# Kernel optimization log

Measured on AMD Instinct MI355X. Metric: run time of the kernel, lower is better.

Reference implementation:

```python
import math
import jax
import jax.numpy as jnp
from jax import lax

D_MODEL = 1024
BATCH = 8
SEQ = 4096
DEPTH = 2

GRID_W = 64
CTX_LEN = 256
EPS = 1e-6
N_MOD = 9
FFN_HIDDEN = 2816

DA_HEADS = 4
DA_DH = 64
DA_DV = 2 * DA_DH
DA_WIDTH = DA_HEADS * DA_DV
Q_BLOCK = 128
ROPE_BASE = 10000.0
ROPE_PAIRS = DA_DH // 4

HY_WIDTH = 256
HY_ORDER = 2
HY_EMB = 33
HY_BANDS = (HY_EMB - 1) // 2
HY_FILTER_HIDDEN = 64
HY_FAST_DECAY = 0.3
HY_SLOW_DECAY = 1.5
HY_TARGET = 1e-2

SG_WIDTH = 256
SG_GROUPS = 4
SG_CHUNK = 128

N_BRANCH = 3
MIX_WIDTH = DA_WIDTH + HY_WIDTH + SG_WIDTH
HY_OFF = 3 * DA_WIDTH
SG_OFF = HY_OFF + (HY_ORDER + 1) * HY_WIDTH
IN_WIDTH = SG_OFF + 2 * SG_WIDTH


def rms_norm(x, gain):
    xf = x.astype(jnp.float32)
    y = xf * lax.rsqrt(jnp.mean(xf * xf, axis=-1, keepdims=True) + EPS)
    return (y * gain.astype(jnp.float32)).astype(x.dtype)


def layer_norm(x, gain, bias):
    xf = x.astype(jnp.float32)
    mu = jnp.mean(xf, axis=-1, keepdims=True)
    var = jnp.mean(jnp.square(xf - mu), axis=-1, keepdims=True)
    y = (xf - mu) * lax.rsqrt(var + EPS)
    return (y * gain.astype(jnp.float32) + bias.astype(jnp.float32)).astype(x.dtype)


def adaln_input(x, mod, i, gain):
    shift = mod[:, 3 * i][:, None]
    scale = mod[:, 3 * i + 1][:, None]
    return rms_norm(x, gain) * (1.0 + scale) + shift


def adaln_gate(mod, i):
    return mod[:, 3 * i + 2][:, None]


def macaron_ffn(xs, mod, i, gain, w_up, w_down):
    h = adaln_input(xs, mod, i, gain)
    a, b = jnp.split(h @ w_up, 2, axis=-1)
    return xs + 0.5 * adaln_gate(mod, i) * ((jax.nn.silu(a) * b) @ w_down)


def axial_rope_tables(n_tokens):
    rows = n_tokens // GRID_W
    row = jnp.repeat(jnp.arange(rows), GRID_W)
    col = jnp.tile(jnp.arange(GRID_W), rows)
    inv = ROPE_BASE ** (-jnp.arange(ROPE_PAIRS, dtype=jnp.float32) / ROPE_PAIRS)
    ang = jnp.stack([row, col], axis=-1).astype(jnp.float32)[:, :, None] * inv
    return jnp.cos(ang), jnp.sin(ang)


def apply_rope(x, cos, sin):
    shp = x.shape
    xr = x.reshape(shp[:-1] + (2, 2, ROPE_PAIRS))
    x1, x2 = xr[..., 0, :], xr[..., 1, :]
    c = cos[None, :, None, None].astype(x.dtype)
    s = sin[None, :, None, None].astype(x.dtype)
    out = jnp.stack([x1 * c - x2 * s, x1 * s + x2 * c], axis=-2)
    return out.reshape(shp)


def split_qkv(proj, qk_gain):
    b, n = proj.shape[:2]
    q = proj[..., :DA_WIDTH].reshape(b, n, DA_HEADS, 2, DA_DH)
    k = proj[..., DA_WIDTH:2 * DA_WIDTH].reshape(b, n, DA_HEADS, 2, DA_DH)
    v = proj[..., 2 * DA_WIDTH:3 * DA_WIDTH].reshape(b, n, DA_HEADS, DA_DV)
    return rms_norm(q, qk_gain[0]), rms_norm(k, qk_gain[1]), v


def diff_softmax_attend(q, k, v, lam):
    s = jnp.einsum('bqhcd,bkhcd->bhcqk', q, k).astype(jnp.float32) * (DA_DH ** -0.5)
    p = jax.nn.softmax(s, axis=-1)
    a = (p[:, :, 0] - lam * p[:, :, 1]).astype(v.dtype)
    return jnp.einsum('bhqk,bkhe->bqhe', a, v)


def diff_attention(pl, pc, cos, sin, qk_gain, lam_vecs, subln, layer_idx, with_ctx):
    lam_init = 0.8 - 0.6 * math.exp(-0.3 * layer_idx)
    lv = lam_vecs.astype(jnp.float32)
    lam = jnp.exp(jnp.sum(lv[0] * lv[1])) - jnp.exp(jnp.sum(lv[2] * lv[3])) + lam_init
    ql, kl, vl = split_qkv(pl, qk_gain)
    qc, kc, vc = split_qkv(pc, qk_gain)
    ql = apply_rope(ql, cos, sin)
    kl = apply_rope(kl, cos, sin)
    k_all = jnp.concatenate([kc, kl], axis=1)
    v_all = jnp.concatenate([vc, vl], axis=1)
    b, n = pl.shape[:2]
    nb = n // Q_BLOCK
    qb = ql.reshape(b, nb, Q_BLOCK, DA_HEADS, 2, DA_DH).swapaxes(0, 1)
    ol = lax.map(lambda qi: diff_softmax_attend(qi, k_all, v_all, lam), qb)
    ol = ol.swapaxes(0, 1).reshape(b, n, DA_HEADS, DA_DV)

    def head_out(o):
        return (rms_norm(o, subln) * (1.0 - lam_init)).reshape(o.shape[0], o.shape[1], DA_WIDTH)

    yl = head_out(ol)
    yc = head_out(diff_softmax_attend(qc, kc, vc, lam)) if with_ctx else None
    return yl, yc


def short_conv(u, w, b):
    up = jnp.pad(u, ((0, 0), (1, 1), (0, 0)))
    return up[:, :-2] * w[0] + up[:, 1:-1] * w[1] + up[:, 2:] * w[2] + b


def hyena_filters(n, w1, b1, w2, b2, freq, w3):
    f32 = jnp.float32
    t = jnp.linspace(0.0, 1.0, n, dtype=f32)[:, None]
    w = (2.0 * math.pi / n) * jnp.arange(n, dtype=f32)[:, None]
    bands = jnp.linspace(1e-4, HY_BANDS - 1, HY_BANDS, dtype=f32)
    z = jnp.concatenate([t, jnp.cos(bands * w), -jnp.sin(bands * w)], axis=-1)
    h = jnp.sin(freq * (z @ w1 + b1))
    h = jnp.sin(freq * (h @ w2 + b2))
    h = (h @ w3).astype(f32).reshape(n, 2, HY_ORDER, HY_WIDTH)
    max_decay = math.log(HY_TARGET) / HY_FAST_DECAY
    min_decay = math.log(HY_TARGET) / HY_SLOW_DECAY
    deltas = jnp.linspace(min_decay, max_decay, HY_ORDER * HY_WIDTH, dtype=f32).reshape(HY_ORDER, HY_WIDTH)
    h = h * jnp.exp(-t[:, :, None] * jnp.abs(deltas))[:, None]
    filt = jnp.concatenate([h[:, 0], jnp.zeros((1, HY_ORDER, HY_WIDTH), f32), jnp.flip(h[1:, 1], axis=0)], axis=0)
    return filt / jnp.sum(jnp.abs(filt), axis=0, keepdims=True)


def bidir_fftconv(u, filt, bias):
    n = u.shape[1]
    uf = jnp.fft.rfft(u.astype(jnp.float32), n=2 * n, axis=1)
    ff = jnp.fft.rfft(filt, n=2 * n, axis=0)
    y = jnp.fft.irfft(uf * ff[None], n=2 * n, axis=1)[:, :n]
    return (y + u.astype(jnp.float32) * bias).astype(u.dtype)


def hyena_branch(proj, conv_w, conv_b, filt_params, skip):
    n = proj.shape[1]
    u = short_conv(proj, conv_w, conv_b)
    v, x1, x2 = jnp.split(u, 3, axis=-1)
    filt = hyena_filters(n, *filt_params)
    z = x1 * bidir_fftconv(v, filt[:, 0], skip[0])
    return x2 * bidir_fftconv(z, filt[:, 1], skip[1])


def sgu_branch(proj, ln_g, ln_b, w_s, b_s):
    b, n = proj.shape[:2]
    u, v = jnp.split(jax.nn.gelu(proj, approximate=False), 2, axis=-1)
    v = layer_norm(v, ln_g, ln_b)
    v = v.reshape(b, n // SG_CHUNK, SG_CHUNK, SG_GROUPS, SG_WIDTH // SG_GROUPS)
    v = jnp.einsum('gij,bnjgc->bnigc', w_s, v) + jnp.transpose(b_s)[None, None, :, :, None]
    return u * v.reshape(b, n, SG_WIDTH)


def merge_branches(h, ya, yb, yc, gate_w, gate_b, w_br, w_o):
    ga, gb, gc = jnp.split(jax.nn.sigmoid(h @ gate_w + gate_b), N_BRANCH, axis=-1)
    m = (ga * (ya @ w_br[:DA_WIDTH])
         + gb * (yb @ w_br[DA_WIDTH:DA_WIDTH + HY_WIDTH])
         + gc * (yc @ w_br[DA_WIDTH + HY_WIDTH:]))
    return m @ w_o


def setup_inputs(seed: int = 0) -> dict:
    key = jax.random.key(seed)
    ks = iter(jax.random.split(key, 32))
    f32 = jnp.float32

    def nrm(shape, scale):
        return jax.random.normal(next(ks), shape, f32) * scale

    L = DEPTH
    return {
        'x': nrm((BATCH, SEQ, D_MODEL), 1.0),
        'c': nrm((BATCH, D_MODEL), 1.0),
        'ctx': nrm((BATCH, CTX_LEN, D_MODEL), 1.0),
        'c_ctx': nrm((D_MODEL,), 1.0),
        'ada_w': nrm((L, D_MODEL, N_MOD * D_MODEL), D_MODEL ** -0.5),
        'ada_b': nrm((L, N_MOD * D_MODEL), 0.02),
        'norm_g': 1.0 + nrm((L, 3, D_MODEL), 0.02),
        'ffn_up': nrm((L, 2, D_MODEL, 2 * FFN_HIDDEN), D_MODEL ** -0.5),
        'ffn_down': nrm((L, 2, FFN_HIDDEN, D_MODEL), FFN_HIDDEN ** -0.5),
        'w_in': nrm((L, D_MODEL, IN_WIDTH), D_MODEL ** -0.5),
        'da_qk_gain': 1.0 + nrm((L, 2, DA_DH), 0.02),
        'da_lambda': nrm((L, 4, DA_DH), 0.1),
        'da_subln': 1.0 + nrm((L, DA_DV), 0.02),
        'hy_conv_w': nrm((L, 3, (HY_ORDER + 1) * HY_WIDTH), 0.5),
        'hy_conv_b': nrm((L, (HY_ORDER + 1) * HY_WIDTH), 0.02),
        'hy_f_w1': nrm((L, HY_EMB, HY_FILTER_HIDDEN), HY_EMB ** -0.5),
        'hy_f_b1': nrm((L, HY_FILTER_HIDDEN), 0.1),
        'hy_f_w2': nrm((L, HY_FILTER_HIDDEN, HY_FILTER_HIDDEN), HY_FILTER_HIDDEN ** -0.5),
        'hy_f_b2': nrm((L, HY_FILTER_HIDDEN), 0.1),
        'hy_f_freq': 1.0 + nrm((L, HY_FILTER_HIDDEN), 0.05),
        'hy_f_w3': nrm((L, HY_FILTER_HIDDEN, 2 * HY_ORDER * HY_WIDTH), HY_FILTER_HIDDEN ** -0.5),
        'hy_skip': nrm((L, HY_ORDER, HY_WIDTH), 0.5),
        'sg_ln_g': 1.0 + nrm((L, SG_WIDTH), 0.02),
        'sg_ln_b': nrm((L, SG_WIDTH), 0.02),
        'sg_w': nrm((L, SG_GROUPS, SG_CHUNK, SG_CHUNK), SG_CHUNK ** -0.5),
        'sg_b': 1.0 + nrm((L, SG_GROUPS, SG_CHUNK), 0.02),
        'gate_w': nrm((L, D_MODEL, N_BRANCH * D_MODEL), D_MODEL ** -0.5),
        'gate_b': nrm((L, N_BRANCH * D_MODEL), 0.02),
        'w_br': nrm((L, MIX_WIDTH, D_MODEL), DA_WIDTH ** -0.5),
        'w_o': nrm((L, D_MODEL, D_MODEL), D_MODEL ** -0.5),
    }


def reference(x, c, ctx, c_ctx, ada_w, ada_b, norm_g, ffn_up, ffn_down, w_in, da_qk_gain, da_lambda, da_subln,
              hy_conv_w, hy_conv_b, hy_f_w1, hy_f_b1, hy_f_w2, hy_f_b2, hy_f_freq, hy_f_w3, hy_skip,
              sg_ln_g, sg_ln_b, sg_w, sg_b, gate_w, gate_b, w_br, w_o):
    cos, sin = axial_rope_tables(x.shape[1])
    s_lat = jax.nn.silu(c)
    s_ctx = jax.nn.silu(c_ctx)[None]
    xl, xc = x, ctx
    for l in range(DEPTH):
        last = l == DEPTH - 1
        mod_l = (s_lat @ ada_w[l] + ada_b[l]).reshape(-1, N_MOD, D_MODEL)
        mod_c = (s_ctx @ ada_w[l] + ada_b[l]).reshape(1, N_MOD, D_MODEL)

        xl = macaron_ffn(xl, mod_l, 0, norm_g[l, 0], ffn_up[l, 0], ffn_down[l, 0])
        xc = macaron_ffn(xc, mod_c, 0, norm_g[l, 0], ffn_up[l, 0], ffn_down[l, 0])

        hl = adaln_input(xl, mod_l, 1, norm_g[l, 1])
        hc = adaln_input(xc, mod_c, 1, norm_g[l, 1])
        pl = hl @ w_in[l]
        pc = hc @ w_in[l]
        filt_params = (hy_f_w1[l], hy_f_b1[l], hy_f_w2[l], hy_f_b2[l], hy_f_freq[l], hy_f_w3[l])
        ya_l, ya_c = diff_attention(pl, pc, cos, sin, da_qk_gain[l], da_lambda[l], da_subln[l], l, not last)
        yb_l = hyena_branch(pl[..., HY_OFF:SG_OFF], hy_conv_w[l], hy_conv_b[l], filt_params, hy_skip[l])
        yc_l = sgu_branch(pl[..., SG_OFF:], sg_ln_g[l], sg_ln_b[l], sg_w[l], sg_b[l])
        xl = xl + adaln_gate(mod_l, 1) * merge_branches(hl, ya_l, yb_l, yc_l, gate_w[l], gate_b[l], w_br[l], w_o[l])

        xl = macaron_ffn(xl, mod_l, 2, norm_g[l, 2], ffn_up[l, 1], ffn_down[l, 1])

        if not last:
# ... rest of the reference not shown
```

## Files before the change

kernel.hip:

```cpp
#include <hip/hip_runtime.h>
#include <hip/hip_cooperative_groups.h>
#include <cstdio>
namespace cg = cooperative_groups;

#define LAS __attribute__((address_space(3)))
typedef unsigned short bf16_t;
typedef short bf16x8 __attribute__((ext_vector_type(8)));
typedef float f32x2 __attribute__((ext_vector_type(2)));
typedef float f32x4 __attribute__((ext_vector_type(4)));
typedef float f32x16 __attribute__((ext_vector_type(16)));
typedef unsigned u32x2 __attribute__((ext_vector_type(2)));
typedef unsigned u32x4 __attribute__((ext_vector_type(4)));
typedef __bf16 bf16v2 __attribute__((ext_vector_type(2)));

constexpr int NT = 512;
#ifndef REP_ATT
#define REP_ATT 1
#endif
#ifndef REP_HY
#define REP_HY 1
#endif
#ifndef REP_AUX
#define REP_AUX 1
#endif
// ... 606 lines not shown
            if (i < nmod) { mod_item(p, smem, i); continue; }
            i -= nmod;
            if (i < nf) { filt_item(p, smem, l, 4096, i, (float*)(p.ws + O_FILT), (float*)(p.ws + O_L1P)); continue; }
            i -= nf;
            filt_item(p, smem, l, 256, i, (float*)(p.ws + O_FILTC), (float*)(p.ws + O_L1PC));
        }
        wconv_tiles(p, smem, l, nw);
    }
}

__device__ __forceinline__ void norm_phase(const Params& p, int l, int sub, int M, bool first, const bf16_t* xl) {
    const float* PART = (const float*)(p.ws + O_PART);
    const int tid = TID(), lane = tid & 63, wv = tid >> 6;
    const float* MOD = (const float*)(p.ws + O_MOD) + (size_t)l * 9 * 9216;
    const float* gn = p.norm_g + ((size_t)l * 3 + sub) * 1024;
    float* XC = (float*)(p.ws + O_XC);
    bf16_t* H = (bf16_t*)(p.ws + O_H);
    const int rstep = gridDim.x * 8;
    for (int rep = 0; rep < REP_NORM; ++rep)
    for (int r0 = blockIdx.x * 8 + wv; r0 < M; r0 += 4 * rstep) {
        f32x4 v[4][4]; float ss[4];
#pragma unroll
        for (int k = 0; k < 4; ++k) {
            const int r = r0 + k * rstep; ss[k] = 0.f;
            if (r >= M) { continue; }
            if (r >= TL) {
                const float* src = (first ? p.ctx : XC) + (size_t)(r - TL) * 1024;
#pragma unroll
                for (int i = 0; i < 4; ++i) { const size_t o = (size_t)(r - TL) * 1024 + i * 256 + lane * 4; v[k][i] = *(const f32x4*)(src + i * 256 + lane * 4);
                    if (!first) { v[k][i] += *(const f32x4*)(PART + o); v[k][i] += *(const f32x4*)(PART + 2048 * 1024 + o); v[k][i] += *(const f32x4*)(PART + 2 * 2048 * 1024 + o); v[k][i] += *(const f32x4*)(PART + 3 * 2048 * 1024 + o); } }
            } else if (first) {
                const float* src = p.x + (size_t)r * 1024;
#pragma unroll
                for (int i = 0; i < 4; ++i) v[k][i] = *(const f32x4*)(src + i * 256 + lane * 4);
            } else {
                const bf16_t* src = xl + (size_t)r * 1024;
#pragma unroll
                for (int i = 0; i < 4; ++i) { const u32x2 w = *(const u32x2*)(src + i * 256 + lane * 4); v[k][i] = (f32x4){bflo(w.x), bfhi(w.x), bflo(w.y), bfhi(w.y)}; }
            }
        }
#pragma unroll
        for (int k = 0; k < 4; ++k) {
            const int r = r0 + k * rstep;
            if (r >= M) continue;
            if (r >= TL) {
#pragma unroll
                for (int i = 0; i < 4; ++i) *(f32x4*)(XC + (size_t)(r - TL) * 1024 + i * 256 + lane * 4) = v[k][i];
            } else if (first) {
                bf16_t* dstx = (bf16_t*)p.out + (size_t)r * 1024;
#pragma unroll
                for (int i = 0; i < 4; ++i) { u32x2 w; w.x = pk2(v[k][i][0], v[k][i][1]); w.y = pk2(v[k][i][2], v[k][i][3]); *(u32x2*)(dstx + i * 256 + lane * 4) = w; v[k][i] = (f32x4){bflo(w.x), bfhi(w.x), bflo(w.y), bfhi(w.y)}; }
            }
            float s2 = 0.f;
#pragma unroll
            for (int i = 0; i < 4; ++i) s2 += v[k][i][0] * v[k][i][0] + v[k][i][1] * v[k][i][1] + v[k][i][2] * v[k][i][2] + v[k][i][3] * v[k][i][3];
            s2 = wave_sum(s2);
            const float rinv = rsqrtf(s2 * (1.0f / 1024.0f) + 1e-6f);
            const int mr = r < TL ? (r >> 12) : 8;
            const float* sh = MOD + (size_t)mr * 9216 + (3 * sub) * 1024;
            const float* sc = sh + 1024;
#pragma unroll
            for (int i = 0; i < 4; ++i) {
                const int c = i * 256 + lane * 4;
                const f32x4 g4 = *(const f32x4*)(gn + c), s4 = *(const f32x4*)(sc + c), h4 = *(const f32x4*)(sh + c);
                const f32x4 y = v[k][i] * rinv * g4 * (s4 + 1.0f) + h4;
                u32x2 w; w.x = pk2(y[0], y[1]); w.y = pk2(y[2], y[3]);
                *(u32x2*)(H + (size_t)r * 1024 + c) = w;
            }
        }
    }
}

#define ZI(i) ((i) + ((i) >> 4))
__device__ __forceinline__ f32x2 cmul(f32x2 a, f32x2 b) { return (f32x2){a.x * b.x - a.y * b.y, a.x * b.y + a.y * b.x}; }
__device__ __forceinline__ f32x2 cmulc(f32x2 a, f32x2 b) { return (f32x2){a.x * b.x + a.y * b.y, a.y * b.x - a.x * b.y}; }
__device__ __forceinline__ void dif8(f32x2 (&x)[8]) {
    const float C = 0.70710678118654752f;
    { f32x2 t;
      t = x[0] - x[4]; x[0] += x[4]; x[4] = t;
      t = x[1] - x[5]; x[1] += x[5]; x[5] = (f32x2){C * (t.x + t.y), C * (t.y - t.x)};
      t = x[2] - x[6]; x[2] += x[6]; x[6] = (f32x2){t.y, -t.x};
      t = x[3] - x[7]; x[3] += x[7]; x[7] = (f32x2){C * (t.y - t.x), -C * (t.x + t.y)}; }
#pragma unroll
    for (int b = 0; b < 8; b += 4) { f32x2 t;
      t = x[b] - x[b + 2]; x[b] += x[b + 2]; x[b + 2] = t;
      t = x[b + 1] - x[b + 3]; x[b + 1] += x[b + 3]; x[b + 3] = (f32x2){t.y, -t.x}; }
#pragma unroll
    for (int b = 0; b < 8; b += 2) { const f32x2 t = x[b] - x[b + 1]; x[b] += x[b + 1]; x[b + 1] = t; }
}
__device__ __forceinline__ void idif8(f32x2 (&x)[8]) {
    const float C = 0.70710678118654752f;
#pragma unroll
    for (int b = 0; b < 8; b += 2) { const f32x2 t = x[b] - x[b + 1]; x[b] += x[b + 1]; x[b + 1] = t; }
#pragma unroll
    for (int b = 0; b < 8; b += 4) { f32x2 v, u;
      v = x[b + 2]; u = x[b]; x[b] = u + v; x[b + 2] = u - v;
      v = (f32x2){-x[b + 3].y, x[b + 3].x}; u = x[b + 1]; x[b + 1] = u + v; x[b + 3] = u - v; }
    { f32x2 v, u, t;
      v = x[4]; u = x[0]; x[0] = u + v; x[4] = u - v;
      t = x[5]; v = (f32x2){C * (t.x - t.y), C * (t.x + t.y)}; u = x[1]; x[1] = u + v; x[5] = u - v;
      t = x[6]; v = (f32x2){-t.y, t.x}; u = x[2]; x[2] = u + v; x[6] = u - v;
      t = x[7]; v = (f32x2){-C * (t.x + t.y), C * (t.x - t.y)}; u = x[3]; x[3] = u + v; x[7] = u - v; }
}
__device__ __forceinline__ void twid8(f32x2 (&x)[8], int pidx, int L, bool conj) {
    const float rev = -(float)pidx / (float)L;
    const float s = __builtin_amdgcn_sinf(rev), c = __builtin_amdgcn_cosf(rev);
    const f32x2 w1 = {c, s}; const f32x2 w2 = cmul(w1, w1), w3 = cmul(w2, w1), w4 = cmul(w2, w2), w5 = cmul(w4, w1), w6 = cmul(w3, w3), w7 = cmul(w4, w3);
    if (!conj) { x[1] = cmul(x[1], w4); x[2] = cmul(x[2], w2); x[3] = cmul(x[3], w6); x[4] = cmul(x[4], w1); x[5] = cmul(x[5], w5); x[6] = cmul(x[6], w3); x[7] = cmul(x[7], w7); }
    else { x[1] = cmulc(x[1], w4); x[2] = cmulc(x[2], w2); x[3] = cmulc(x[3], w6); x[4] = cmulc(x[4], w1); x[5] = cmulc(x[5], w5); x[6] = cmulc(x[6], w3); x[7] = cmulc(x[7], w7); }
}
__device__ __forceinline__ void fft_fwd(f32x2* z) {
    const int tid = TID();
#pragma unroll 1
    for (int L = 8192; L >= 16; L >>= 3) {
        const int S = L >> 3;
#pragma unroll
        for (int qq = 0; qq < 2; ++qq) { const int q = tid + qq * NT;
            const int pidx = q & (S - 1), B = (q / S) * L + pidx;
            f32x2 x[8];
#pragma unroll
            for (int j = 0; j < 8; ++j) x[j] = z[ZI(B + j * S)];
            dif8(x); twid8(x, pidx, L, false);
#pragma unroll
            for (int j = 0; j < 8; ++j) z[ZI(B + j * S)] = x[j];
        }
        __syncthreads();
    }
#pragma unroll 4
    for (int q = tid; q < 4096; q += NT) { const f32x2 a = z[ZI(2 * q)], b = z[ZI(2 * q + 1)]; z[ZI(2 * q)] = a + b; z[ZI(2 * q + 1)] = a - b; }
    __syncthreads();
}
__device__ __forceinline__ void fft_inv(f32x2* z) {
    const int tid = TID();
#pragma unroll 4
    for (int q = tid; q < 4096; q += NT) { const f32x2 a = z[ZI(2 * q)], b = z[ZI(2 * q + 1)]; z[ZI(2 * q)] = a + b; z[ZI(2 * q + 1)] = a - b; }
    __syncthreads();
#pragma unroll 1
    for (int L = 16; L <= 8192; L <<= 3) {
        const int S = L >> 3;
#pragma unroll
        for (int qq = 0; qq < 2; ++qq) { const int q = tid + qq * NT;
            const int pidx = q & (S - 1), B = (q / S) * L + pidx;
            f32x2 x[8];
#pragma unroll
            for (int j = 0; j < 8; ++j) x[j] = z[ZI(B + j * S)];
            twid8(x, pidx, L, true); idif8(x);
#pragma unroll
            for (int j = 0; j < 8; ++j) z[ZI(B + j * S)] = x[j];
        }
        __syncthreads();
    }
}

__device__ __forceinline__ void filtfft_item(const Params& p, unsigned char* smem, int oc) {
    f32x2* z = (f32x2*)smem;
    float* red = (float*)(smem + 8704 * 8);
    const int tid = TID();
    const float* filt = (const float*)(p.ws + O_FILT) + (size_t)oc * 8192;
    const float* l1p = (const float*)(p.ws + O_L1P);
    __syncthreads();
#pragma unroll 4
    for (int i = tid; i < 8192; i += NT) z[ZI(i)] = (f32x2){filt[i], 0.f};
    if (tid < 256) red[tid] = l1p[(size_t)tid * 1024 + oc] + l1p[(size_t)tid * 1024 + 512 + oc];
    __syncthreads();
    if (tid < 64) { float v = red[tid] + red[tid + 64] + red[tid + 128] + red[tid + 192]; v = wave_sum(v); if (tid == 0) red[256] = v; }
    fft_fwd(z);
    const float sc = 1.0f / (red[256] * 8192.0f);
    f32x2* fh = (f32x2*)(p.ws + O_FH) + (size_t)oc * 8192;
#pragma unroll 4
    for (int i = tid; i < 8192; i += NT) fh[i] = z[ZI(i)] * sc;
}

__device__ __forceinline__ void hyfft_item(const Params& p, unsigned char* smem, int l, int ch, int bp) {
    f32x2* z = (f32x2*)smem;
    f32x2* zz = (f32x2*)(smem + 8704 * 8);
    const int tid = TID();
    const bf16_t* HV = (const bf16_t*)(p.ws + O_HV);
    const bf16_t* v0 = HV + ((size_t)(2 * bp) * 768 + ch) * 4096; const bf16_t* v1 = v0 + (size_t)768 * 4096;
    const f32x2* fh0 = (const f32x2*)(p.ws + O_FH) + (size_t)ch * 8192; const f32x2* fh1 = fh0 + (size_t)256 * 8192;
    const float sk0 = p.hy_skip[(size_t)l * 512 + ch], sk1 = p.hy_skip[(size_t)l * 512 + 256 + ch];
    bf16_t a0[8], a1[8];
#pragma unroll
    for (int k = 0; k < 8; ++k) { a0[k] = v0[tid + k * NT]; a1[k] = v1[tid + k * NT]; }
    f32x2 fr[16];
#pragma unroll
    for (int k = 0; k < 16; ++k) fr[k] = fh0[tid + k * NT];
    __syncthreads();
#pragma unroll
    for (int k = 0; k < 8; ++k) { const int t = tid + k * NT; z[ZI(t)] = (f32x2){bf2f(a0[k]), bf2f(a1[k])}; z[ZI(4096 + t)] = (f32x2){0.f, 0.f}; }
    __syncthreads();
    fft_fwd(z);
#pragma unroll
    for (int k = 0; k < 16; ++k) { const int i = tid + k * NT; z[ZI(i)] = cmul(z[ZI(i)], fr[k]); }
    bf16_t x0[8], x1[8];
#pragma unroll
    for (int k = 0; k < 8; ++k) { x0[k] = v0[(size_t)256 * 4096 + tid + k * NT]; x1[k] = v1[(size_t)256 * 4096 + tid + k * NT]; }
#pragma unroll
    for (int k = 0; k < 16; ++k) fr[k] = fh1[tid + k * NT];
    __syncthreads();
    fft_inv(z);
#pragma unroll
    for (int k = 0; k < 8; ++k) {
        const int t = tid + k * NT;
        f32x2 y = z[ZI(t)];
        y.x += bf2f(a0[k]) * sk0; y.y += bf2f(a1[k]) * sk0;
        const f32x2 zv = {bf2f(x0[k]) * y.x, bf2f(x1[k]) * y.y};
        zz[t] = zv; z[ZI(t)] = zv; z[ZI(4096 + t)] = (f32x2){0.f, 0.f};
    }
    __syncthreads();
    fft_fwd(z);
#pragma unroll
    for (int k = 0; k < 16; ++k) { const int i = tid + k * NT; z[ZI(i)] = cmul(z[ZI(i)], fr[k]); }
#pragma unroll
    for (int k = 0; k < 8; ++k) { x0[k] = v0[(size_t)512 * 4096 + tid + k * NT]; x1[k] = v1[(size_t)512 * 4096 + tid + k * NT]; }
    __syncthreads();
    fft_inv(z);
    bf16_t* YBT = (bf16_t*)(p.ws + O_YBT);
    bf16_t* o0 = YBT + ((size_t)(2 * bp) * 256 + ch) * 4096; bf16_t* o1 = o0 + (size_t)256 * 4096;
#pragma unroll
    for (int k = 0; k < 8; ++k) {
        const int t = tid + k * NT;
        const f32x2 y = z[ZI(t)] + zz[t] * sk1;
        o0[t] = f2bf(bf2f(x0[k]) * y.x); o1[t] = f2bf(bf2f(x1[k]) * y.y);
    }
}

__device__ __forceinline__ void hyctx_item(const Params& p, unsigned char* smem, int l, int b, int cp) {
    float* f1 = (float*)smem;
    float* f2 = f1 + 1024;
    float* vv = f2 + 1024;
    float* zc = vv + 512;
    float* red = zc + 512;
    const int tid = TID(), hf = tid >> 8, t = tid & 255, ch = cp * 2 + hf;
    const float* FC = (const float*)(p.ws + O_FILTC); const float* l1p = (const float*)(p.ws + O_L1PC);
    const bf16_t* HVC = (const bf16_t*)(p.ws + O_HVC) + ((size_t)b * 768 + ch) * 256;
    __syncthreads();
    f1[hf * 512 + t] = FC[(size_t)ch * 512 + t]; f1[hf * 512 + 256 + t] = FC[(size_t)ch * 512 + 256 + t];
    f2[hf * 512 + t] = FC[(size_t)(256 + ch) * 512 + t]; f2[hf * 512 + 256 + t] = FC[(size_t)(256 + ch) * 512 + 256 + t];
    const float vt = bf2f(HVC[t]); vv[hf * 256 + t] = vt;
    if (t < 2) { float s = 0.f; for (int it = 0; it < 16; ++it) s += l1p[(size_t)it * 1024 + t * 256 + ch] + l1p[(size_t)it * 1024 + 512 + t * 256 + ch]; red[hf * 2 + t] = s; }
    __syncthreads();
    float a = 0.f;
    for (int s = 0; s < 256; ++s) a += f1[hf * 512 + ((t - s) & 511)] * vv[hf * 256 + s];
    const float y1 = a / red[hf * 2 + 0] + vt * p.hy_skip[(size_t)l * 512 + ch];
    const float zt = bf2f(HVC[(size_t)256 * 256 + t]) * y1; zc[hf * 256 + t] = zt;
    __syncthreads();
    float a2 = 0.f;
    for (int s = 0; s < 256; ++s) a2 += f2[hf * 512 + ((t - s) & 511)] * zc[hf * 256 + s];
    const float y2 = a2 / red[hf * 2 + 1] + zt * p.hy_skip[(size_t)l * 512 + 256 + ch];
    bf16_t* YBTC = (bf16_t*)(p.ws + O_YBTC);
    YBTC[((size_t)b * 256 + ch) * 256 + t] = f2bf(bf2f(HVC[(size_t)512 * 256 + t]) * y2);
}

__device__ __forceinline__ void qk_item(const Params& p, int l, int item, bool dry = false) {
    unsigned zmask = 0u; asm volatile("" : "+v"(zmask));
    const int vi = item * NT + TID();
    const int per = 64 * NK;
    const int which = vi / per, rem = vi % per, kidx = rem % NK;
    bf16_t* ptr = (bf16_t*)(p.ws + (which ? O_KN : O_QN)) + (size_t)rem * 64;
    u32x4 raw[8];
#pragma unroll
    for (int i = 0; i < 8; ++i) raw[i] = *(const u32x4*)(ptr + i * 8);
    float ss = 0.f;
#pragma unroll
    for (int i = 0; i < 8; ++i) { const u32x4 w = raw[i];
        const float a0 = bflo(w.x), a1 = bfhi(w.x), a2 = bflo(w.y), a3 = bfhi(w.y), a4 = bflo(w.z), a5 = bfhi(w.z), a6 = bflo(w.w), a7 = bfhi(w.w);
        ss += a0 * a0 + a1 * a1 + a2 * a2 + a3 * a3 + a4 * a4 + a5 * a5 + a6 * a6 + a7 * a7; }
    const float qs = which ? 1.0f : (0.125f * 1.4426950408889634f);
    const float rinv = rsqrtf(ss * (1.0f / 64.0f) + 1e-6f) * qs;
    const float* gain = p.qk_gain + (size_t)l * 128 + (which ? 64 : 0);
    const bool rope = kidx >= 256;
    const int t = kidx - 256;
#pragma unroll
    for (int a1 = 0; a1 < 2; ++a1) {
        float v[32];
#pragma unroll
        for (int i = 0; i < 4; ++i) { const u32x4 w = raw[a1 * 4 + i];
            v[i * 8 + 0] = bflo(w.x); v[i * 8 + 1] = bfhi(w.x); v[i * 8 + 2] = bflo(w.y); v[i * 8 + 3] = bfhi(w.y);
            v[i * 8 + 4] = bflo(w.z); v[i * 8 + 5] = bfhi(w.z); v[i * 8 + 6] = bflo(w.w); v[i * 8 + 7] = bfhi(w.w); }
#pragma unroll
        for (int i = 0; i < 32; ++i) v[i] = v[i] * rinv * gain[a1 * 32 + i];
        if (rope) {
            const float pos = (float)(a1 ? (t & 63) : (t >> 6));
#pragma unroll
            for (int q = 0; q < 16; ++q) {
                const float inv = exp2f(-(float)q * (13.287712379549449f / 16.0f));
                float sn, cs; __sincosf(pos * inv, &sn, &cs);
                const float x1 = v[q], x2 = v[16 + q];
                v[q] = x1 * cs - x2 * sn; v[16 + q] = x1 * sn + x2 * cs;
            }
        }
#pragma unroll
        for (int i = 0; i < 4; ++i) { u32x4 w; w.x = pk2(v[i * 8], v[i * 8 + 1]); w.y = pk2(v[i * 8 + 2], v[i * 8 + 3]);
            w.z = pk2(v[i * 8 + 4], v[i * 8 + 5]); w.w = pk2(v[i * 8 + 6], v[i * 8 + 7]);
            if (dry) { const u32x4 o = raw[a1 * 4 + i]; w = (u32x4){o.x ^ (w.x & zmask), o.y ^ (w.y & zmask), o.z ^ (w.z & zmask), o.w ^ (w.w & zmask)}; }
            *(u32x4*)(ptr + a1 * 32 + i * 8) = w; }
    }
}

__device__ __forceinline__ void vt_item(const Params& p, unsigned char* smem, int tb) {
    bf16_t* tile = (bf16_t*)smem;
    const int tid = TID(), r0 = tb * 64;
    const bf16_t* src = (const bf16_t*)(p.ws + O_VRAW) + (size_t)r0 * 512;
    __syncthreads();
#pragma unroll
    for (int i = 0; i < 8; ++i) { const int e = tid + i * NT, rr = e >> 6, sg = e & 63; *(u32x4*)(tile + rr * 520 + sg * 8) = *(const u32x4*)(src + (size_t)rr * 512 + sg * 8); }
    __syncthreads();
    int b, kidx0; row_bk(r0, b, kidx0);
    bf16_t* dst = (bf16_t*)(p.ws + O_VT) + ((size_t)b * 512 + tid) * NK + kidx0;
#pragma unroll
    for (int s = 0; s < 8; ++s) {
        unsigned w[4];
#pragma unroll
        for (int j = 0; j < 4; ++j) w[j] = (unsigned)tile[(s * 8 + 2 * j) * 520 + tid] | ((unsigned)tile[(s * 8 + 2 * j + 1) * 520 + tid] << 16);
        *(u32x4*)(dst + s * 8) = (u32x4){w[0], w[1], w[2], w[3]};
    }
}

__device__ __forceinline__ void hyconv_item(const Params& p, unsigned char* smem, int l, int tb) {
    bf16_t* tile = (bf16_t*)smem;
    const int tid = TID(), r0 = tb * 64;
    const bool lat = r0 < TL;
    const int n = lat ? 4096 : 256, rb = lat ? r0 : r0 - TL, b = rb / n, t0 = rb % n;
    const bf16_t* src = (const bf16_t*)(p.ws + O_HYRAW);
    __syncthreads();
    for (int e = tid; e < 66 * 96; e += NT) {
        const int rr = e / 96, sg = e % 96, t = t0 - 1 + rr;
        u32x4 w = {0u, 0u, 0u, 0u};
        if (t >= 0 && t < n) w = *(const u32x4*)(src + (size_t)(r0 - 1 + rr) * 768 + sg * 8);
        *(u32x4*)(tile + rr * 776 + sg * 8) = w;
    }
    __syncthreads();
    const float* cw = p.hy_conv_w + (size_t)l * 3 * 768; const float* cb = p.hy_conv_b + (size_t)l * 768;
    for (int c = tid; c < 768; c += NT) {
        const float w0 = cw[c], w1 = cw[768 + c], w2 = cw[1536 + c], bb = cb[c];
        bf16_t* dst = lat ? (bf16_t*)(p.ws + O_HV) + ((size_t)b * 768 + c) * 4096 + t0 : (bf16_t*)(p.ws + O_HVC) + ((size_t)b * 768 + c) * 256 + t0;
        float pm = bf2f(tile[c]), pc = bf2f(tile[776 + c]);
#pragma unroll
        for (int s = 0; s < 8; ++s) {
            float o[8];
#pragma unroll
            for (int j = 0; j < 8; ++j) { const float pn = bf2f(tile[(s * 8 + j + 2) * 776 + c]); o[j] = pm * w0 + pc * w1 + pn * w2 + bb; pm = pc; pc = pn; }
            *(u32x4*)(dst + s * 8) = (u32x4){pk2(o[0], o[1]), pk2(o[2], o[3]), pk2(o[4], o[5]), pk2(o[6], o[7])};
        }
    }
}

__device__ __forceinline__ float gelu_exact(float v) { return 0.5f * v * (1.0f + erff(v * 0.70710678118654752f)); }
__device__ __forceinline__ void sgu_item(const Params& p, unsigned char* smem, int l, int ci) {
    bf16_t* vt = (bf16_t*)smem;
    const int tid = TID(), lane = tid & 63, wv = __builtin_amdgcn_readfirstlane(tid >> 6), r0 = ci * 128;
    const bf16_t* src = (const bf16_t*)(p.ws + O_SGRAW) + (size_t)r0 * 512;
    const float* lg = p.sg_ln_g + (size_t)l * 256; const float* lb = p.sg_ln_b + (size_t)l * 256;
    __syncthreads();
    {
        const f32x4 g4 = *(const f32x4*)(lg + lane * 4), b4 = *(const f32x4*)(lb + lane * 4);
        u32x2 wr_[16];
#pragma unroll
        for (int k = 0; k < 16; ++k) wr_[k] = *(const u32x2*)(src + (size_t)(wv + 8 * k) * 512 + 256 + lane * 4);
#pragma unroll
        for (int k = 0; k < 16; ++k) {
            const int rr = wv + 8 * k; const u32x2 w = wr_[k];
            float a[4] = {gelu_exact(bflo(w.x)), gelu_exact(bfhi(w.x)), gelu_exact(bflo(w.y)), gelu_exact(bfhi(w.y))};
            const float mu = wave_sum(a[0] + a[1] + a[2] + a[3]) * (1.0f / 256.0f);
            float d[4]; float sq = 0.f;
#pragma unroll
            for (int j = 0; j < 4; ++j) { d[j] = a[j] - mu; sq += d[j] * d[j]; }
            const float rstd = rsqrtf(wave_sum(sq) * (1.0f / 256.0f) + 1e-6f);
#pragma unroll
            for (int j = 0; j < 4; ++j) vt[(lane * 4 + j) * 136 + rr] = f2bf(d[j] * rstd * g4[j] + b4[j]);
        }
    }
    __syncthreads();
    const int g = wv & 3, ih = wv >> 2, l32 = lane & 31, kg = lane >> 5;
    const float* wsb = p.sg_w + ((size_t)l * 4 + g) * 128 * 128;
    const float* bsb = p.sg_b + ((size_t)l * 4 + g) * 128;
    bf16_t* yc = (bf16_t*)(p.ws + O_YCAT) + 768;
#pragma unroll 1
    for (int ib = 0; ib < 2; ++ib) {
        const int i0 = ih * 64 + ib * 32;
        f32x16 acc0, acc1;
#pragma unroll
        for (int r = 0; r < 16; ++r) { acc0[r] = 0.f; acc1[r] = 0.f; }
        const float* wrow = wsb + (size_t)(i0 + l32) * 128 + 8 * kg;
#pragma unroll
        for (int ks = 0; ks < 8; ++ks) {
            const f32x4 w0 = *(const f32x4*)(wrow + 16 * ks), w1 = *(const f32x4*)(wrow + 16 * ks + 4);
            const u32x4 aw = {pk2(w0[0], w0[1]), pk2(w0[2], w0[3]), pk2(w1[0], w1[1]), pk2(w1[2], w1[3])};
            const bf16x8 af = __builtin_bit_cast(bf16x8, aw);
            const bf16x8 b0 = *(const bf16x8*)(vt + (g * 64 + l32) * 136 + 16 * ks + 8 * kg);
            const bf16x8 b1 = *(const bf16x8*)(vt + (g * 64 + 32 + l32) * 136 + 16 * ks + 8 * kg);
            acc0 = __builtin_amdgcn_mfma_f32_32x32x16_bf16(af, b0, acc0, 0, 0, 0);
            acc1 = __builtin_amdgcn_mfma_f32_32x32x16_bf16(af, b1, acc1, 0, 0, 0);
        }
#pragma unroll
        for (int r = 0; r < 16; ++r) {
            const int i = i0 + 8 * (r >> 2) + 4 * kg + (r & 3);
            const float bi = bsb[i];
            const int c0 = g * 64 + l32, c1 = c0 + 32;
            const float u0 = gelu_exact(bf2f(src[(size_t)i * 512 + c0])), u1 = gelu_exact(bf2f(src[(size_t)i * 512 + c1]));
            yc[(size_t)(r0 + i) * 1024 + c0] = f2bf(u0 * (acc0[r] + bi));
            yc[(size_t)(r0 + i) * 1024 + c1] = f2bf(u1 * (acc1[r] + bi));
        }
    }
}

__device__ __forceinline__ void prep_phase(const Params& p, unsigned char* smem, int l) {
    const int n_sg = 0, n_hy = 544, n_vt = 544, n_qk = 1088;
    const int total = n_sg + n_hy + n_vt + n_qk;
    for (int it = blockIdx.x; it < total; it += gridDim.x) {
        int i = it;
        if (i < n_sg) { for (int rep = 0; rep < REP_SGU; ++rep) sgu_item(p, smem, l, i); continue; }
        i -= n_sg;
        if (i < n_hy) { for (int rep = 0; rep < REP_PREP; ++rep) hyconv_item(p, smem, l, i); continue; }
        i -= n_hy;
        if (i < n_vt) { for (int rep = 0; rep < REP_PREP; ++rep) vt_item(p, smem, i); continue; }
        i -= n_vt;
#if REP_QK > 1
        qk_item(p, l, i, true);
#endif
        qk_item(p, l, i);
    }
}

__device__ __forceinline__ void attn_item(const Params& p, unsigned char* smem, int b, int h, int comp, int q0, int rowbase, int nkt) {
    constexpr int ABUF = 64 * 72 + 128 * 72;
    bf16_t* Ks = (bf16_t*)smem;
    bf16_t* Vs = Ks + 64 * 72;
    const int tid = TID(), lane = tid & 63, w = tid >> 6, l32 = lane & 31, g = lane >> 5;
    const size_t hc = (size_t)((b * 4 + h) * 2 + comp);
    const bf16_t* Qb = (const bf16_t*)(p.ws + O_QN) + (hc * NK + q0 + 32 * w + l32) * 64;
    const bf16_t* Kb = (const bf16_t*)(p.ws + O_KN) + hc * NK * 64;
    const bf16_t* Vb = (const bf16_t*)(p.ws + O_VT) + (size_t)((b * 4 + h) * 128) * NK;
    bf16x8 qf[4];
#pragma unroll
    for (int ks = 0; ks < 4; ++ks) qf[ks] = *(const bf16x8*)(Qb + 16 * ks + 8 * g);
    f32x16 O[4];
#pragma unroll
    for (int d = 0; d < 4; ++d)
#pragma unroll
        for (int i = 0; i < 16; ++i) O[d][i] = 0.f;
    float lsum = 0.f;
    const int kkey = tid >> 3, kseg = tid & 7, vdv = tid >> 2, vseg = tid & 3;
    const bf16_t* kg = Kb + (size_t)kkey * 64 + kseg * 8;
    const bf16_t* vg = Vb + (size_t)vdv * NK + vseg * 16;
    u32x4 kreg = *(const u32x4*)kg, vr0 = *(const u32x4*)vg, vr1 = *(const u32x4*)(vg + 8);
    const int pr = (l32 & ~12) | ((l32 & 4) << 1) | ((l32 & 8) >> 1);
    __syncthreads();
    *(u32x4*)(Ks + kkey * 72 + kseg * 8) = kreg; *(u32x4*)(Vs + vdv * 72 + vseg * 16) = vr0; *(u32x4*)(Vs + vdv * 72 + vseg * 16 + 8) = vr1;
    if (nkt > 1) { kreg = *(const u32x4*)(kg + (size_t)64 * 64); vr0 = *(const u32x4*)(vg + 64); vr1 = *(const u32x4*)(vg + 64 + 8); }
    __syncthreads();
    for (int kt = 0; kt < nkt; ++kt) {
        const bf16_t* Kc = Ks + (kt & 1) * ABUF; const bf16_t* Vc = Vs + (kt & 1) * ABUF;
        if (kt + 1 < nkt) {
            bf16_t* Kn = Ks + ((kt + 1) & 1) * ABUF; bf16_t* Vn = Vs + ((kt + 1) & 1) * ABUF;
            *(u32x4*)(Kn + kkey * 72 + kseg * 8) = kreg; *(u32x4*)(Vn + vdv * 72 + vseg * 16) = vr0; *(u32x4*)(Vn + vdv * 72 + vseg * 16 + 8) = vr1;
            if (kt + 2 < nkt) { kreg = *(const u32x4*)(kg + (size_t)(kt + 2) * 64 * 64); vr0 = *(const u32x4*)(vg + (kt + 2) * 64); vr1 = *(const u32x4*)(vg + (kt + 2) * 64 + 8); }
        }
        f32x16 S0, S1;
#pragma unroll
        for (int i = 0; i < 16; ++i) { S0[i] = 0.f; S1[i] = 0.f; }
#pragma unroll
        for (int ks = 0; ks < 4; ++ks) {
            const bf16x8 ka = *(const bf16x8*)(Kc + pr * 72 + 16 * ks + 8 * g);
            const bf16x8 kb = *(const bf16x8*)(Kc + (32 + pr) * 72 + 16 * ks + 8 * g);
            S0 = __builtin_amdgcn_mfma_f32_32x32x16_bf16(ka, qf[ks], S0, 0, 0, 0);
            S1 = __builtin_amdgcn_mfma_f32_32x32x16_bf16(kb, qf[ks], S1, 0, 0, 0);
        }
#pragma unroll
        for (int i = 0; i < 16; ++i) { S0[i] = __builtin_amdgcn_exp2f(S0[i]); S1[i] = __builtin_amdgcn_exp2f(S1[i]); lsum += S0[i] + S1[i]; }
#pragma unroll
        for (int kb2 = 0; kb2 < 2; ++kb2)
#pragma unroll
            for (int s = 0; s < 2; ++s) {
                u32x4 pw;
                if (kb2 == 0) { pw.x = pk2(S0[8 * s], S0[8 * s + 1]); pw.y = pk2(S0[8 * s + 2], S0[8 * s + 3]); pw.z = pk2(S0[8 * s + 4], S0[8 * s + 5]); pw.w = pk2(S0[8 * s + 6], S0[8 * s + 7]); }
                else { pw.x = pk2(S1[8 * s], S1[8 * s + 1]); pw.y = pk2(S1[8 * s + 2], S1[8 * s + 3]); pw.z = pk2(S1[8 * s + 4], S1[8 * s + 5]); pw.w = pk2(S1[8 * s + 6], S1[8 * s + 7]); }
                const bf16x8 pf = __builtin_bit_cast(bf16x8, pw);
#pragma unroll
                for (int d = 0; d < 4; ++d) {
                    const bf16x8 va = *(const bf16x8*)(Vc + (d * 32 + l32) * 72 + kb2 * 32 + 16 * s + 8 * g);
                    O[d] = __builtin_amdgcn_mfma_f32_32x32x16_bf16(va, pf, O[d], 0, 0, 0);
                }
            }
        __syncthreads();
    }
    lsum += __shfl_xor(lsum, 32);
    const float inv = 1.0f / lsum;
    bf16_t* ob = (bf16_t*)(p.ws + O_OC) + ((size_t)(rowbase + 32 * w + l32) * 8 + h * 2 + comp) * 128;
#pragma unroll
    for (int d = 0; d < 4; ++d)
#pragma unroll
        for (int i4 = 0; i4 < 4; ++i4) {
            u32x2 o; o.x = pk2(O[d][4 * i4] * inv, O[d][4 * i4 + 1] * inv); o.y = pk2(O[d][4 * i4 + 2] * inv, O[d][4 * i4 + 3] * inv);
            *(u32x2*)(ob + d * 32 + 8 * i4 + 4 * g) = o;
        }
}

__device__ __forceinline__ void mix_phase(const Params& p, unsigned char* smem, int l) {
    const int n_al = 1024, n_ac = (l == 0) ? 64 : 0, n_hf = 1024, n_hc = (l == 0) ? 1024 : 0;
    const int total = n_al + n_ac + n_hf + n_hc;
    for (int it = blockIdx.x; it < total; it += gridDim.x) {
        int i = it;
        if (i < n_al) { const int comp = i & 1, h = (i >> 1) & 3, qt = (i >> 3) & 15, b = i >> 7; for (int rep = 0; rep < REP_ATT; ++rep) attn_item(p, smem, b, h, comp, 256 + qt * 256, b * 4096 + qt * 256, 68); continue; }
        i -= n_al;
        if (i < n_ac) { const int comp = i & 1, h = (i >> 1) & 3, b = i >> 3; attn_item(p, smem, b, h, comp, 0, TL + b * 256, 4); continue; }
        i -= n_ac;
        if (i < n_hf) { for (int rep = 0; rep < REP_HY; ++rep) hyfft_item(p, smem, l, i >> 2, i & 3); continue; }
        i -= n_hf;
        for (int rep = 0; rep < REP_MISC; ++rep) hyctx_item(p, smem, l, i >> 7, i & 127);
    }
}

__device__ __forceinline__ void ybt_item(const Params& p, unsigned char* smem, int tb) {
    bf16_t* tile = (bf16_t*)smem;
    const int tid = TID(), r0 = tb * 64;
    const bool lat = r0 < TL;
    const int n = lat ? 4096 : 256, rb = lat ? r0 : r0 - TL, b = rb / n, t0 = rb % n;
    const bf16_t* src = (lat ? (const bf16_t*)(p.ws + O_YBT) : (const bf16_t*)(p.ws + O_YBTC)) + (size_t)b * 256 * n + t0;
    __syncthreads();
#pragma unroll
    for (int i = 0; i < 4; ++i) { const int e = tid + i * NT, ch = e >> 3, sg = e & 7; *(u32x4*)(tile + ch * 72 + sg * 8) = *(const u32x4*)(src + (size_t)ch * n + sg * 8); }
    __syncthreads();
    bf16_t* yb = (bf16_t*)(p.ws + O_YCAT) + 512;
#pragma unroll
    for (int i = 0; i < 4; ++i) {
        const int e = tid + i * NT, rr = e >> 5, sg = e & 31;
        unsigned w[4];
#pragma unroll
        for (int j = 0; j < 4; ++j) w[j] = (unsigned)tile[(sg * 8 + 2 * j) * 72 + rr] | ((unsigned)tile[(sg * 8 + 2 * j + 1) * 72 + rr] << 16);
        *(u32x4*)(yb + (size_t)(r0 + rr) * 1024 + sg * 8) = (u32x4){w[0], w[1], w[2], w[3]};
    }
}
__device__ __forceinline__ void post_phase(const Params& p, unsigned char* smem, int l, int M) {
    const int n_sg = M / 128, nb = M / 64;
    for (int it = blockIdx.x; it < n_sg + nb; it += gridDim.x) {
        if (it < n_sg) { for (int rep = 0; rep < REP_SGU; ++rep) sgu_item(p, smem, l, it); }
        else ybt_item(p, smem, it - n_sg);
    }
    const int tid = TID(), lane = tid & 63, wv = tid >> 6;
    const float* lv = p.da_lambda + (size_t)l * 256;
    const float d01 = wave_sum(lv[lane] * lv[64 + lane]), d23 = wave_sum(lv[128 + lane] * lv[192 + lane]);
    const float lam_init = 0.8f - 0.6f * expf(-0.3f * (float)l);
    const float lam = expf(d01) - expf(d23) + lam_init;
    const float* sub = p.da_subln + (size_t)l * 128;
    const float s0 = sub[2 * lane] * (1.0f - lam_init), s1 = sub[2 * lane + 1] * (1.0f - lam_init);
    const bf16_t* OC = (const bf16_t*)(p.ws + O_OC);
    bf16_t* YA = (bf16_t*)(p.ws + O_YCAT);
    const int vstep = gridDim.x * 8;
    for (int v0i = blockIdx.x * 8 + wv; v0i < M * 4; v0i += 4 * vstep) {
        unsigned aw[4], bw[4];
#pragma unroll
        for (int k = 0; k < 4; ++k) { const int vi = v0i + k * vstep; aw[k] = 0u; bw[k] = 0u;
            if (vi < M * 4) { const bf16_t* o0 = OC + (size_t)vi * 256; aw[k] = *(const unsigned*)(o0 + 2 * lane); bw[k] = *(const unsigned*)(o0 + 128 + 2 * lane); } }
#pragma unroll
        for (int k = 0; k < 4; ++k) { const int vi = v0i + k * vstep;
            if (vi < M * 4) {
                const float x0 = bflo(aw[k]) - lam * bflo(bw[k]), x1 = bfhi(aw[k]) - lam * bfhi(bw[k]);
                const float rinv = rsqrtf(wave_sum(x0 * x0 + x1 * x1) * (1.0f / 128.0f) + 1e-6f);
                *(unsigned*)(YA + (size_t)(vi >> 2) * 1024 + (vi & 3) * 128 + 2 * lane) = pk2(x0 * rinv * s0, x1 * rinv * s1);
            } }
    }
}

template <int l> __device__ __forceinline__ void layer_body(unsigned char* smem) {
        const int Mfull = TT, Mpost = (l == 0) ? TT : TL;
        { const Params q = opq(smem); norm_phase(q, l, 0, Mfull, l == 0, (const bf16_t*)q.out); if (l == 1) aux_phase(q, smem, 1); }
        gsync(smem);
        for (int rep = 0; rep < REP_UP; ++rep) { const Params q = opq(smem); EpiSwiglu E; E.G = (bf16_t*)(q.ws + O_GH); run_gemm(smem, (const bf16_t*)(q.ws + O_H), (const bf16_t*)(q.ws + O_WUP0), Mfull, 5632, 1024, E); }
        gsync(smem);
        { const Params q = opq(smem); EpiResid E; E.xin = (const bf16_t*)q.out; E.xout = (bf16_t*)q.out; E.fout = nullptr; E.xc = (float*)(q.ws + O_XC); E.part = (float*)(q.ws + O_PART); E.mod = (const float*)(q.ws + O_MOD) + (size_t)l * 9 * 9216; E.gofs = 2 * 1024; E.coef = 0.5f;
          run_gemm(smem, (const bf16_t*)(q.ws + O_GH), (const bf16_t*)(q.ws + O_WDN0), Mfull, 1024, 2816, E, true);
          for (int rep = 1; rep < REP_DN; ++rep) { E.coef = 0.f; run_gemm(smem, (const bf16_t*)(q.ws + O_GH), (const bf16_t*)(q.ws + O_WDN0), Mfull, 1024, 2816, E); } }
        gsync(smem);
        { const Params q = opq(smem); norm_phase(q, l, 1, Mfull, false, (const bf16_t*)q.out); for (int rep = 0; rep < REP_MISC; ++rep) for (int it = blockIdx.x; it < 512; it += gridDim.x) filtfft_item(q, smem, it); }
        gsync(smem);
        for (int rep = 0; rep < REP_G3; ++rep) { const Params q = opq(smem); EpiIn E; E.qn = (bf16_t*)(q.ws + O_QN); E.kn = (bf16_t*)(q.ws + O_KN); E.vraw = (bf16_t*)(q.ws + O_VRAW); E.hyraw = (bf16_t*)(q.ws + O_HYRAW); E.sgraw = (bf16_t*)(q.ws + O_SGRAW);
          run_gemm(smem, (const bf16_t*)(q.ws + O_H), (const bf16_t*)(q.ws + O_WIN), Mfull, 2816, 1024, E); }
        gsync(smem);
        { const Params q = opq(smem); prep_phase(q, smem, l); }
        gsync(smem);
        { const Params q = opq(smem); mix_phase(q, smem, l); }
        gsync(smem);
        for (int rep = 0; rep < REP_MISC; ++rep) { const Params q = opq(smem); post_phase(q, smem, l, Mpost); }
        gsync(smem);
#pragma unroll 1
        for (int rep9 = 0; rep9 < REP_P9; ++rep9) {
            { const Params q = opq(smem); EpiGate3 E; E.g3 = (bf16_t*)(q.ws + O_G3); E.bias = q.gate_b + (size_t)l * 3072;
              run_gemm(smem, (const bf16_t*)(q.ws + O_H), (const bf16_t*)(q.ws + O_WG), Mpost, 3072, 1024, E); }
            gsync(smem);
            { const Params q = opq(smem); EpiMergeR E; E.g3 = (const bf16_t*)(q.ws + O_G3); E.mb = (bf16_t*)(q.ws + O_MB);
              run_gemm(smem, (const bf16_t*)(q.ws + O_YCAT), (const bf16_t*)(q.ws + O_WBR), Mpost, 1024, 1024, E); }
        }
        gsync(smem);
        { const Params q = opq(smem); EpiResid E; E.xin = (const bf16_t*)q.out; E.xout = (l == 1) ? (bf16_t*)(q.ws + O_XALT) : (bf16_t*)q.out; E.fout = nullptr; E.xc = (float*)(q.ws + O_XC); E.part = (float*)(q.ws + O_PART); E.mod = (const float*)(q.ws + O_MOD) + (size_t)l * 9 * 9216; E.gofs = 5 * 1024; E.coef = 1.0f;
          run_gemm(smem, (const bf16_t*)(q.ws + O_MB), (const bf16_t*)(q.ws + O_WO), Mpost, 1024, 1024, E, l == 0);
          for (int rep = 1; rep < REP_G3; ++rep) { E.coef = 0.f; run_gemm(smem, (const bf16_t*)(q.ws + O_MB), (const bf16_t*)(q.ws + O_WO), Mpost, 1024, 1024, E); } }
        gsync(smem);
        { const Params q = opq(smem); norm_phase(q, l, 2, Mpost, false, (l == 1) ? (const bf16_t*)(q.ws + O_XALT) : (const bf16_t*)q.out); }
        gsync(smem);
        for (int rep = 0; rep < REP_UP; ++rep) { const Params q = opq(smem); EpiSwiglu E; E.G = (bf16_t*)(q.ws + O_GH); run_gemm(smem, (const bf16_t*)(q.ws + O_H), (const bf16_t*)(q.ws + O_WUP1), Mpost, 5632, 1024, E); }
        gsync(smem);
        { const Params q = opq(smem); EpiResid E; E.xin = (l == 1) ? (const bf16_t*)(q.ws + O_XALT) : (const bf16_t*)q.out; E.xout = (bf16_t*)q.out; E.fout = (l == 1) ? q.out : nullptr; E.xc = (float*)(q.ws + O_XC); E.part = (float*)(q.ws + O_PART); E.mod = (const float*)(q.ws + O_MOD) + (size_t)l * 9 * 9216; E.gofs = 8 * 1024; E.coef = 0.5f;
          run_gemm(smem, (const bf16_t*)(q.ws + O_GH), (const bf16_t*)(q.ws + O_WDN1), Mpost, 1024, 2816, E, l == 0); }
}

__global__ void __launch_bounds__(512, 2) fwd_megakernel(Params p) {
    extern __shared__ __attribute__((aligned(16))) unsigned char smem[];
    cg::grid_group grid = cg::this_grid();
    if (threadIdx.x == 0) {
        *(Params*)(smem + POFF) = p;
        volatile unsigned* st = (volatile unsigned*)(smem + POFF + 256); st[0] = 0u; st[1] = 0u;
        xb_add(&((unsigned*)(p.ws + O_BAR))[XB_XCNT(xb_xcc_id())], 1u);
    }
    __syncthreads();
    { const Params q = opq(smem); aux_phase(q, smem, 0); }
    grid.sync();
    layer_body<0>(smem);
    gsync(smem);
    layer_body<1>(smem);
}

extern "C" void kernel_launch(void* const* d_in, const int* in_sizes, int n_in, void* d_out, int out_size, void* d_ws, size_t ws_size, hipStream_t stream) {
    if (ws_size < WS_NEED) { fprintf(stderr, "workspace too small: need %zu have %zu\n", (size_t)WS_NEED, ws_size); return; }
    static int grid_blocks = 0;
    if (!grid_blocks) {
        hipFuncSetAttribute((const void*)fwd_megakernel, hipFuncAttributeMaxDynamicSharedMemorySize, LDS_BYTES);
        int dev = 0, cus = 0, per_cu = 0;
        hipGetDevice(&dev);
        hipDeviceGetAttribute(&cus, hipDeviceAttributeMultiprocessorCount, dev);
        hipOccupancyMaxActiveBlocksPerMultiprocessor(&per_cu, fwd_megakernel, NT, LDS_BYTES);
        if (per_cu < 1) per_cu = 1;
        grid_blocks = cus;
    }
    Params p{};
    const float** pp = (const float**)&p;
    for (int i = 0; i < 30; ++i) pp[i] = (const float*)d_in[i];
    p.out = (float*)d_out;
    p.ws = (unsigned char*)d_ws;
    hipMemsetAsync((unsigned char*)d_ws + O_BAR, 0, 16384, stream);
    void* args[] = {&p};
    hipError_t e = hipLaunchCooperativeKernel((void*)fwd_megakernel, dim3(grid_blocks), dim3(NT), args, LDS_BYTES, stream);
    if (e != hipSuccess) fprintf(stderr, "cooperative launch failed: %s (grid %d)\n", hipGetErrorString(e), grid_blocks);
}
```

Baseline: 6.006 ms.

## Run two Hyena FFT convolutions concurrently per block with half-block FFTs

Replaces the per-item Hyena FFT convolution, which used the whole 512-thread block on one 8192-point FFT, with a paired variant in which each 256-thread half-block runs its own FFT on a separate LDS buffer for a different batch pair. The work-item count for this branch is halved. Each half keeps inputs and filter spectra in registers and uses half-width FFT routines. This is meant to cut per-item overhead and expose more independent work per barrier. The cost is higher register pressure (32 complex filter values per thread) and double the LDS footprint, which could reduce occupancy.

```diff
diff --git a/kernel.hip b/kernel.hip
--- a/kernel.hip
+++ b/kernel.hip
@@ -782,6 +782,47 @@
     }
 }
 
+__device__ __forceinline__ void fft_fwd_h(f32x2* z, int lt) {
+#pragma unroll 1
+    for (int L = 8192; L >= 16; L >>= 3) {
+        const int S = L >> 3;
+#pragma unroll 2
+        for (int qq = 0; qq < 4; ++qq) { const int q = lt + qq * 256;
+            const int pidx = q & (S - 1), B = (q / S) * L + pidx;
+            f32x2 x[8];
+#pragma unroll
+            for (int j = 0; j < 8; ++j) x[j] = z[ZI(B + j * S)];
+            dif8(x); twid8(x, pidx, L, false);
+#pragma unroll
+            for (int j = 0; j < 8; ++j) z[ZI(B + j * S)] = x[j];
+        }
+        __syncthreads();
+    }
+#pragma unroll 4
+    for (int q = lt; q < 4096; q += 256) { const f32x2 a = z[ZI(2 * q)], b = z[ZI(2 * q + 1)]; z[ZI(2 * q)] = a + b; z[ZI(2 * q + 1)] = a - b; }
+    __syncthreads();
+}
+__device__ __forceinline__ void fft_inv_h(f32x2* z, int lt) {
+#pragma unroll 4
+    for (int q = lt; q < 4096; q += 256) { const f32x2 a = z[ZI(2 * q)], b = z[ZI(2 * q + 1)]; z[ZI(2 * q)] = a + b; z[ZI(2 * q + 1)] = a - b; }
+    __syncthreads();
+#pragma unroll 1
+    for (int L = 16; L <= 8192; L <<= 3) {
+        const int S = L >> 3;
+#pragma unroll 2
+        for (int qq = 0; qq < 4; ++qq) { const int q = lt + qq * 256;
+            const int pidx = q & (S - 1), B = (q / S) * L + pidx;
+            f32x2 x[8];
+#pragma unroll
+            for (int j = 0; j < 8; ++j) x[j] = z[ZI(B + j * S)];
+            twid8(x, pidx, L, true); idif8(x);
+#pragma unroll
+            for (int j = 0; j < 8; ++j) z[ZI(B + j * S)] = x[j];
+        }
+        __syncthreads();
+    }
+}
+
 __device__ __forceinline__ void filtfft_item(const Params& p, unsigned char* smem, int oc) {
     f32x2* z = (f32x2*)smem;
     float* red = (float*)(smem + 8704 * 8);
@@ -852,6 +893,60 @@
         const int t = tid + k * NT;
         const f32x2 y = z[ZI(t)] + zz[t] * sk1;
         o0[t] = f2bf(bf2f(x0[k]) * y.x); o1[t] = f2bf(bf2f(x1[k]) * y.y);
+    }
+}
+
+__device__ __forceinline__ void hyfft_pair(const Params& p, unsigned char* smem, int l, int ch, int pp) {
+    const int tid = TID(), hf = __builtin_amdgcn_readfirstlane(tid >> 8), lt = tid & 255, bp = 2 * pp + hf;
+    f32x2* z = (f32x2*)(smem + (size_t)hf * 8704 * 8);
+    const bf16_t* HV = (const bf16_t*)(p.ws + O_HV);
+    const bf16_t* v0 = HV + ((size_t)(2 * bp) * 768 + ch) * 4096; const bf16_t* v1 = v0 + (size_t)768 * 4096;
+    const f32x2* fh0 = (const f32x2*)(p.ws + O_FH) + (size_t)ch * 8192; const f32x2* fh1 = fh0 + (size_t)256 * 8192;
+    const float sk0 = p.hy_skip[(size_t)l * 512 + ch], sk1 = p.hy_skip[(size_t)l * 512 + 256 + ch];
+    unsigned av[16];
+#pragma unroll
+    for (int k = 0; k < 16; ++k) av[k] = (unsigned)v0[lt + k * 256] | ((unsigned)v1[lt + k * 256] << 16);
+    f32x2 fr[32];
+#pragma unroll
+    for (int k = 0; k < 32; ++k) fr[k] = fh0[lt + k * 256];
+    __syncthreads();
+#pragma unroll
+    for (int k = 0; k < 16; ++k) { const int t = lt + k * 256; z[ZI(t)] = (f32x2){bflo(av[k]), bfhi(av[k])}; z[ZI(4096 + t)] = (f32x2){0.f, 0.f}; }
+    __syncthreads();
+    fft_fwd_h(z, lt);
+#pragma unroll
+    for (int k = 0; k < 32; ++k) { const int i = lt + k * 256; z[ZI(i)] = cmul(z[ZI(i)], fr[k]); }
+    unsigned xv[16];
+#pragma unroll
+    for (int k = 0; k < 16; ++k) xv[k] = (unsigned)v0[(size_t)256 * 4096 + lt + k * 256] | ((unsigned)v1[(size_t)256 * 4096 + lt + k * 256] << 16);
+#pragma unroll
+    for (int k = 0; k < 32; ++k) fr[k] = fh1[lt + k * 256];
+    __syncthreads();
+    fft_inv_h(z, lt);
+    f32x2 zz[16];
+#pragma unroll
+    for (int k = 0; k < 16; ++k) {
+        const int t = lt + k * 256;
+        f32x2 y = z[ZI(t)];
+        y.x += bflo(av[k]) * sk0; y.y += bfhi(av[k]) * sk0;
+        const f32x2 zv = {bflo(xv[k]) * y.x, bfhi(xv[k]) * y.y};
+        zz[k] = zv; z[ZI(t)] = zv; z[ZI(4096 + t)] = (f32x2){0.f, 0.f};
+    }
+    __syncthreads();
+    fft_fwd_h(z, lt);
+#pragma unroll
+    for (int k = 0; k < 32; ++k) { const int i = lt + k * 256; z[ZI(i)] = cmul(z[ZI(i)], fr[k]); }
+#pragma unroll
+    for (int k = 0; k < 16; ++k) xv[k] = (unsigned)v0[(size_t)512 * 4096 + lt + k * 256] | ((unsigned)v1[(size_t)512 * 4096 + lt + k * 256] << 16);
+    __syncthreads();
+    fft_inv_h(z, lt);
+    bf16_t* YBT = (bf16_t*)(p.ws + O_YBT);
+    bf16_t* o0 = YBT + ((size_t)(2 * bp) * 256 + ch) * 4096; bf16_t* o1 = o0 + (size_t)256 * 4096;
+#pragma unroll
+    for (int k = 0; k < 16; ++k) {
+        const int t = lt + k * 256;
+        const f32x2 y = z[ZI(t)] + zz[k] * sk1;
+        o0[t] = f2bf(bflo(xv[k]) * y.x); o1[t] = f2bf(bfhi(xv[k]) * y.y);
     }
 }
 
@@ -1128,7 +1223,7 @@
 }
 
 __device__ __forceinline__ void mix_phase(const Params& p, unsigned char* smem, int l) {
-    const int n_al = 1024, n_ac = (l == 0) ? 64 : 0, n_hf = 1024, n_hc = (l == 0) ? 1024 : 0;
+    const int n_al = 1024, n_ac = (l == 0) ? 64 : 0, n_hf = 512, n_hc = (l == 0) ? 1024 : 0;
     const int total = n_al + n_ac + n_hf + n_hc;
     for (int it = blockIdx.x; it < total; it += gridDim.x) {
         int i = it;
@@ -1136,7 +1231,7 @@
         i -= n_al;
         if (i < n_ac) { const int comp = i & 1, h = (i >> 1) & 3, b = i >> 3; attn_item(p, smem, b, h, comp, 0, TL + b * 256, 4); continue; }
         i -= n_ac;
-        if (i < n_hf) { for (int rep = 0; rep < REP_HY; ++rep) hyfft_item(p, smem, l, i >> 2, i & 3); continue; }
+        if (i < n_hf) { for (int rep = 0; rep < REP_HY; ++rep) hyfft_pair(p, smem, l, i >> 1, i & 1); continue; }
         i -= n_hf;
         for (int rep = 0; rep < REP_MISC; ++rep) hyctx_item(p, smem, l, i >> 7, i & 127);
     }
```

New measurement: 5.986 ms. About the same (-0.3%).
